# Optimization experiments

Measured on AMD Instinct MI355X. Metric: run time of the kernel, lower is better.

## Reference

```python
"""Hybrid bidirectional encoder block: parallel gated merge of a short gated convolution
mixer and a bidirectional gated DeltaNet linear-attention mixer, with adaLN conditioning.

Inputs:
  x            (BATCH, SEQ, D_MODEL)      residual stream
  c            (BATCH, D_MODEL)           per-sequence conditioning vector
  per-layer parameters stacked on a leading DEPTH axis
Output:
  y            (BATCH, SEQ, D_MODEL)      final-RMSNormed residual stream
"""
import jax, jax.numpy as jnp
from jax import lax
import numpy as np

D_MODEL = 1024
BATCH = 2
SEQ = 8192
DEPTH = 1

D_CONV = D_MODEL
CONV_A_WIDTH = 3
GDN_HEADS = D_MODEL // 128
HEAD_K = 128
HEAD_V = 128
KEY_DIM = GDN_HEADS * HEAD_K
VAL_DIM = GDN_HEADS * HEAD_V
CONV_QKV_WIDTH = 5
N_DIR = 2
CHUNK = 64
NORM_EPS = 1e-6
L2_EPS = 1e-6
SPLITS = (D_CONV, D_CONV, D_CONV, D_CONV,
          KEY_DIM, KEY_DIM, VAL_DIM, VAL_DIM,
          N_DIR * GDN_HEADS, N_DIR * GDN_HEADS,
          D_MODEL, D_MODEL)
N_IN = sum(SPLITS)


def rmsnorm(x, w):
    xf = x.astype(jnp.float32)
    y = xf * lax.rsqrt(jnp.mean(xf * xf, axis=-1, keepdims=True) + NORM_EPS)
    return (y * w.astype(jnp.float32)).astype(x.dtype)


def l2norm(x):
    return x * lax.rsqrt(jnp.sum(x * x, axis=-1, keepdims=True) + L2_EPS)


def dwconv_centred(x, w):
    k = w.shape[0]
    return lax.conv_general_dilated(
        x, w[:, None, :].astype(x.dtype), window_strides=(1,),
        padding=[(k // 2, k // 2)], dimension_numbers=('NWC', 'WIO', 'NWC'),
        feature_group_count=x.shape[-1])


def gated_delta_chunked(q, k, v, g, beta):
    """Gated delta rule S_t = a_t S_{t-1}(I - b_t k_t k_t^T) + b_t v_t k_t^T, o_t = S_t q_t.
    q, k: (B, H, S, dk) l2-normalised; v: (B, H, S, dv); g: (B, H, S) log-decay; beta: (B, H, S).
    Returns (B, H, S, dv). All float32."""
    bsz, nh, slen, dk = q.shape
    dv = v.shape[-1]
    nc = slen // CHUNK
    q = q * (dk ** -0.5)
    q = q.reshape(bsz, nh, nc, CHUNK, dk)
    k = k.reshape(bsz, nh, nc, CHUNK, dk)
    v = v.reshape(bsz, nh, nc, CHUNK, dv)
    beta = beta.reshape(bsz, nh, nc, CHUNK)
    g = jnp.cumsum(g.reshape(bsz, nh, nc, CHUNK), axis=-1)
    idx = jnp.arange(CHUNK)
    incl = idx[:, None] >= idx[None, :]
    strict = idx[:, None] > idx[None, :]
    diff = g[..., :, None] - g[..., None, :]
    decay = jnp.where(incl, jnp.exp(jnp.where(incl, diff, 0.0)), 0.0)
    kk = jnp.einsum('bhnid,bhnjd->bhnij', k, k)
    lower = jnp.where(strict, beta[..., :, None] * kk * decay, 0.0)
    eye = jnp.eye(CHUNK, dtype=q.dtype)
    tmat = lax.linalg.triangular_solve(eye + lower, jnp.broadcast_to(eye, lower.shape),
                                       left_side=True, lower=True, unit_diagonal=True)
    eg = jnp.exp(g)
    u = jnp.einsum('bhnij,bhnjd->bhnid', tmat, v * beta[..., None])
    w = jnp.einsum('bhnij,bhnjd->bhnid', tmat, k * (beta * eg)[..., None])
    a_qk = jnp.einsum('bhnid,bhnjd->bhnij', q, k) * decay
    q_dec = q * eg[..., None]
    g_last = g[..., -1]
    k_dec = k * jnp.exp(g_last[..., None] - g)[..., None]
    gl = jnp.exp(g_last)
    xs = tuple(jnp.moveaxis(t, 2, 0) for t in (q_dec, k_dec, u, w, a_qk, gl))

    def step(state, inp):
        qd, kd, uu, ww, aqk, gll = inp
        v_new = uu - jnp.einsum('bhcd,bhde->bhce', ww, state)
        o = jnp.einsum('bhcd,bhde->bhce', qd, state) + jnp.einsum('bhij,bhje->bhie', aqk, v_new)
        state = state * gll[..., None, None] + jnp.einsum('bhcd,bhce->bhde', kd, v_new)
        return state, o

    state0 = jnp.zeros((bsz, nh, dk, dv), jnp.float32)
    _, o = lax.scan(step, state0, xs)
    return jnp.moveaxis(o, 0, 2).reshape(bsz, nh, slen, dv)


def setup_inputs(seed: int = 0) -> dict:
    key = jax.random.key(seed)
    ks = jax.random.split(key, 16)
    f32 = jnp.float32
    x = jax.random.normal(ks[0], (BATCH, SEQ, D_MODEL), f32)
    c = jax.random.normal(ks[1], (BATCH, D_MODEL), f32)
    w_ada = jax.random.normal(ks[2], (DEPTH, D_MODEL, 3 * D_MODEL), f32) * D_MODEL ** -0.5
    b_ada = jax.random.normal(ks[3], (DEPTH, 3 * D_MODEL), f32) * 0.02
    norm_w = 1.0 + 0.01 * jax.random.normal(ks[4], (DEPTH, D_MODEL), f32)
    w_in = jax.random.normal(ks[5], (DEPTH, D_MODEL, N_IN), f32) * D_MODEL ** -0.5
    conv_a_w = jax.random.normal(ks[6], (DEPTH, CONV_A_WIDTH, D_CONV), f32) * CONV_A_WIDTH ** -0.5
    conv_qkv_w = jax.random.normal(ks[7], (DEPTH, CONV_QKV_WIDTH, 2 * KEY_DIM + VAL_DIM), f32) * CONV_QKV_WIDTH ** -0.5
    a_log = jnp.log(jax.random.uniform(ks[8], (DEPTH, N_DIR, GDN_HEADS), f32, 1.0, 16.0))
    dt = jnp.exp(jax.random.uniform(ks[9], (DEPTH, N_DIR, GDN_HEADS), f32,
                                    float(np.log(1e-3)), float(np.log(1e-1))))
    dt_bias = dt + jnp.log(-jnp.expm1(-dt))
    gdn_norm_w = 1.0 + 0.01 * jax.random.normal(ks[10], (DEPTH, HEAD_V), f32)
    w_pa = jax.random.normal(ks[11], (DEPTH, D_CONV, D_MODEL), f32) * D_CONV ** -0.5
    w_pb = jax.random.normal(ks[12], (DEPTH, VAL_DIM, D_MODEL), f32) * VAL_DIM ** -0.5
    w_o = jax.random.normal(ks[13], (DEPTH, D_MODEL, D_MODEL), f32) * D_MODEL ** -0.5
    final_norm_w = 1.0 + 0.01 * jax.random.normal(ks[14], (D_MODEL,), f32)
    return {"x": x, "c": c, "w_ada": w_ada, "b_ada": b_ada, "norm_w": norm_w, "w_in": w_in,
            "conv_a_w": conv_a_w, "conv_qkv_w": conv_qkv_w, "a_log": a_log, "dt_bias": dt_bias,
            "gdn_norm_w": gdn_norm_w, "w_pa": w_pa, "w_pb": w_pb, "w_o": w_o,
            "final_norm_w": final_norm_w}


def reference(x, c, w_ada, b_ada, norm_w, w_in, conv_a_w, conv_qkv_w, a_log, dt_bias,
              gdn_norm_w, w_pa, w_pb, w_o, final_norm_w):
    bsz, slen, _ = x.shape
    dt_ = x.dtype
    split_pts = [int(p) for p in np.cumsum(SPLITS)[:-1]]
    for l in range(DEPTH):
        mod = jax.nn.silu(c) @ w_ada[l] + b_ada[l]
        shift, scale, gate = jnp.split(mod, 3, axis=-1)
        h = rmsnorm(x, norm_w[l]) * (1.0 + scale[:, None, :]) + shift[:, None, :]

        proj = h @ w_in[l]
        (a_bg, a_cg, a_x, a_z, q, k, v, z_b, a_raw, b_raw,
         gate_a_raw, gate_b_raw) = jnp.split(proj, split_pts, axis=-1)

        ya = a_cg * dwconv_centred(a_bg * a_x, conv_a_w[l])
        ya = ya * jax.nn.silu(a_z)
        ya = ya @ w_pa[l]

        qkv = jax.nn.silu(dwconv_centred(jnp.concatenate([q, k, v], axis=-1), conv_qkv_w[l]))
        q, k, v = jnp.split(qkv, [KEY_DIM, 2 * KEY_DIM], axis=-1)
        q = l2norm(q.astype(jnp.float32).reshape(bsz, slen, GDN_HEADS, HEAD_K))
        k = l2norm(k.astype(jnp.float32).reshape(bsz, slen, GDN_HEADS, HEAD_K))
        v = v.astype(jnp.float32).reshape(bsz, slen, GDN_HEADS, HEAD_V)
        a_raw = a_raw.astype(jnp.float32).reshape(bsz, slen, N_DIR, GDN_HEADS)
        b_raw = b_raw.astype(jnp.float32).reshape(bsz, slen, N_DIR, GDN_HEADS)
        g = -jnp.exp(a_log[l].astype(jnp.float32)) * jax.nn.softplus(a_raw + dt_bias[l].astype(jnp.float32))
        beta = jax.nn.sigmoid(b_raw)
        q2 = jnp.concatenate([q, jnp.flip(q, 1)], axis=2)
        k2 = jnp.concatenate([k, jnp.flip(k, 1)], axis=2)
        v2 = jnp.concatenate([v, jnp.flip(v, 1)], axis=2)
        g2 = jnp.concatenate([g[:, :, 0], jnp.flip(g[:, :, 1], 1)], axis=2)
        b2 = jnp.concatenate([beta[:, :, 0], jnp.flip(beta[:, :, 1], 1)], axis=2)
        o = gated_delta_chunked(jnp.swapaxes(q2, 1, 2), jnp.swapaxes(k2, 1, 2),
                                jnp.swapaxes(v2, 1, 2), jnp.swapaxes(g2, 1, 2),
                                jnp.swapaxes(b2, 1, 2))
        o = o[:, :GDN_HEADS] + jnp.flip(o[:, GDN_HEADS:], axis=2)
        o = jnp.swapaxes(o, 1, 2)
        o = o * lax.rsqrt(jnp.mean(o * o, axis=-1, keepdims=True) + NORM_EPS) * gdn_norm_w[l].astype(jnp.float32)
        z = z_b.astype(jnp.float32).reshape(bsz, slen, GDN_HEADS, HEAD_V)
        yb = (o * jax.nn.silu(z)).reshape(bsz, slen, VAL_DIM).astype(dt_)
        yb = yb @ w_pb[l]

        merged = jax.nn.sigmoid(gate_a_raw) * ya + jax.nn.sigmoid(gate_b_raw) * yb
        x = x + gate[:, None, :] * (merged @ w_o[l])
    return rmsnorm(x, final_norm_w)
```

## Files before the change

kernel.hip:

```cpp
#include <hip/hip_runtime.h>
#include <hip/hip_cooperative_groups.h>
#include <cstdio>
#include <cstdint>
namespace cg = cooperative_groups;

#define DI __device__ __forceinline__
#define PG8_LAS __attribute__((address_space(3)))
typedef unsigned short bf16_t;
typedef short bf16x8 __attribute__((ext_vector_type(8)));
typedef float f32x4 __attribute__((ext_vector_type(4)));
typedef float f32x2 __attribute__((ext_vector_type(2)));
typedef unsigned u32x4 __attribute__((ext_vector_type(4)));
typedef unsigned u32x2 __attribute__((ext_vector_type(2)));

namespace pg8 {
constexpr int BM = 256, BK = 64, HALF = 128, HTB = HALF * BK * 2, STAGE_BYTES = 8 * HTB, NXCD = 8, WGM = 8;
__host__ __device__ __forceinline__ int lds_byte(int r, int c) { const int st = (r >> 4) * 2 + (c >> 5), rr = r & 15, cc = c & 31, ob = rr * 64 + cc * 2; return st * 1024 + (ob ^ (((ob >> 9) & 1) << 5)); }
__host__ __device__ __forceinline__ void stage_rc(int b, int& R, int& C) { const int st = b / 1024, sb = b % 1024, swz = sb ^ (((sb >> 9) & 1) << 5); R = (st >> 1) * 16 + swz / 64; C = (st & 1) * 32 + (swz % 64) / 2; }
__host__ __device__ __forceinline__ int perm32(int rho) { const int n = rho >> 4, i = rho & 15; return 8 * (i >> 2) + 4 * n + (i & 3); }
struct Unit { int pm, pn; };
struct Gemm { const bf16_t* A; const bf16_t* Bt; int M, N, K; };
struct StaticOrder {
    int nM, nN, nwg, G, c;
    __host__ __device__ void init(int M, int N, int G_, int c_) { nM = M / BM; nN = N / BM; nwg = nM * nN; G = G_; c = c_; }
// ... 212 lines not shown
    }
};
struct EpiB {
    static constexpr bool PERM = true, AFTER_DRAIN = false;
    bf16_t* QKV;
    DI void operator()(const f32x4 (&acc)[2][2][4][2], const pg8::Unit& u, int wr, int wc, int fr, int fq) const {
        const int row0 = u.pm * 256 + wr * 64 + fr, pn = u.pn;
        bf16_t* O = QKV + (size_t)(pn >> 2) * (UNIT / 2) + (size_t)(256 * (pn & 3) + 32 * wc + 8 * fq);
#pragma unroll
        for (int ai = 0; ai < 2; ++ai)
#pragma unroll
            for (int m = 0; m < 4; ++m)
#pragma unroll
                for (int bj = 0; bj < 2; ++bj) {
                    const f32x4 v0 = acc[ai][bj][m][0], v1 = acc[ai][bj][m][1];
                    u32x4 w; w.x = cvt_pk_bf16(v0[0], v0[1]); w.y = cvt_pk_bf16(v0[2], v0[3]); w.z = cvt_pk_bf16(v1[0], v1[1]); w.w = cvt_pk_bf16(v1[2], v1[3]);
                    store_wt16(O + (size_t)(row0 + ai * 128 + m * 16) * D + bj * 128, w);
                }
    }
};
struct EpiYa {
    static constexpr bool PERM = true, AFTER_DRAIN = false;
    bf16_t* SGA;
    DI void operator()(const f32x4 (&acc)[2][2][4][2], const pg8::Unit& u, int wr, int wc, int fr, int fq) const {
        const int row0 = u.pm * 256 + wr * 64 + fr; bf16_t* O = SGA + (size_t)(256 * u.pn + 32 * wc + 8 * fq);
#pragma unroll
        for (int ai = 0; ai < 2; ++ai)
#pragma unroll
            for (int m = 0; m < 4; ++m)
#pragma unroll
                for (int bj = 0; bj < 2; ++bj) {
                    u32x4* p = (u32x4*)(O + (size_t)(row0 + ai * 128 + m * 16) * D + bj * 128);
                    const u32x4 s = *p; const f32x4 v0 = acc[ai][bj][m][0], v1 = acc[ai][bj][m][1];
                    u32x4 w; w.x = cvt_pk_bf16(bf_lo(s.x) * v0[0], bf_hi(s.x) * v0[1]); w.y = cvt_pk_bf16(bf_lo(s.y) * v0[2], bf_hi(s.y) * v0[3]);
                    w.z = cvt_pk_bf16(bf_lo(s.z) * v1[0], bf_hi(s.z) * v1[1]); w.w = cvt_pk_bf16(bf_lo(s.w) * v1[2], bf_hi(s.w) * v1[3]);
                    *p = w;
                }
    }
};
struct EpiYb {
    static constexpr bool PERM = true, AFTER_DRAIN = false;
    bf16_t* MA; const bf16_t* SGB;
    DI void operator()(const f32x4 (&acc)[2][2][4][2], const pg8::Unit& u, int wr, int wc, int fr, int fq) const {
        const int row0 = u.pm * 256 + wr * 64 + fr; const size_t c0 = (size_t)(256 * u.pn + 32 * wc + 8 * fq);
#pragma unroll
        for (int ai = 0; ai < 2; ++ai)
#pragma unroll
            for (int m = 0; m < 4; ++m)
#pragma unroll
                for (int bj = 0; bj < 2; ++bj) {
                    const size_t off = (size_t)(row0 + ai * 128 + m * 16) * D + bj * 128 + c0;
                    u32x4* p = (u32x4*)(MA + off); const u32x4 a = *p; const u32x4 s = *(const u32x4*)(SGB + off);
                    const f32x4 v0 = acc[ai][bj][m][0], v1 = acc[ai][bj][m][1];
                    u32x4 w; w.x = cvt_pk_bf16(bf_lo(a.x) + bf_lo(s.x) * v0[0], bf_hi(a.x) + bf_hi(s.x) * v0[1]); w.y = cvt_pk_bf16(bf_lo(a.y) + bf_lo(s.y) * v0[2], bf_hi(a.y) + bf_hi(s.y) * v0[3]);
                    w.z = cvt_pk_bf16(bf_lo(a.z) + bf_lo(s.z) * v1[0], bf_hi(a.z) + bf_hi(s.z) * v1[1]); w.w = cvt_pk_bf16(bf_lo(a.w) + bf_lo(s.w) * v1[2], bf_hi(a.w) + bf_hi(s.w) * v1[3]);
                    store_wt16(p, w);
                }
    }
};
struct EpiOut {
    static constexpr bool PERM = true, AFTER_DRAIN = false;
    const float* X; const float* GATE; float* XN;
    DI void operator()(const f32x4 (&acc)[2][2][4][2], const pg8::Unit& u, int wr, int wc, int fr, int fq) const {
        const int row0 = u.pm * 256 + wr * 64 + fr; const int c0 = 256 * u.pn + 32 * wc + 8 * fq;
        const float* gp = GATE + (size_t)((u.pm * 256) / SEQ) * D + c0;
        f32x4 gt[2][2];
#pragma unroll
        for (int bj = 0; bj < 2; ++bj) { gt[bj][0] = *(const f32x4*)(gp + bj * 128); gt[bj][1] = *(const f32x4*)(gp + bj * 128 + 4); }
#pragma unroll
        for (int ai = 0; ai < 2; ++ai)
#pragma unroll
            for (int m = 0; m < 4; ++m)
#pragma unroll
                for (int bj = 0; bj < 2; ++bj) {
                    const size_t off = (size_t)(row0 + ai * 128 + m * 16) * D + bj * 128 + c0;
                    const f32x4 x0 = *(const f32x4*)(X + off), x1 = *(const f32x4*)(X + off + 4);
                    *(f32x4*)(XN + off) = x0 + gt[bj][0] * acc[ai][bj][m][0]; *(f32x4*)(XN + off + 4) = x1 + gt[bj][1] * acc[ai][bj][m][1];
                }
    }
};

constexpr size_t WS_PCNT = 255 * MiB + 336 * 1024;
constexpr size_t WS_PSS = 255 * MiB + 512 * 1024;
constexpr size_t WS_PCNT2 = 255 * MiB + 352 * 1024;
struct EpiOutFused {
    static constexpr bool PERM = true, AFTER_DRAIN = true;
    const float* X; const float* GATE; const float* FW; float* OUT; float* PSS; unsigned* PCNT;
    DI void operator()(const f32x4 (&)[2][2][4][2], const pg8::Unit&, int, int, int, int) const {}
    DI void fused(f32x4 (&acc)[2][2][4][2], const pg8::Unit& u, int wr, int wc, int fr, int fq, PG8_LAS unsigned char* lds, int wid, int lane) const {
        PG8_LAS float* P = (PG8_LAS float*)lds;
        PG8_LAS float* S = (PG8_LAS float*)(lds + 4096);
        const int row0 = u.pm * 256 + wr * 64 + fr; const int c0 = 256 * u.pn + 32 * wc + 8 * fq;
        const float* gp = GATE + (size_t)((u.pm * 256) / SEQ) * D + c0;
        f32x4 gt[2][2];
#pragma unroll
        for (int bj = 0; bj < 2; ++bj) { gt[bj][0] = *(const f32x4*)(gp + bj * 128); gt[bj][1] = *(const f32x4*)(gp + bj * 128 + 4); }
#pragma unroll
        for (int ai = 0; ai < 2; ++ai)
#pragma unroll
            for (int m = 0; m < 4; ++m) {
                float s = 0.f;
#pragma unroll
                for (int bj = 0; bj < 2; ++bj) {
                    const size_t off = (size_t)(row0 + ai * 128 + m * 16) * D + bj * 128 + c0;
                    const f32x4 v0 = __builtin_nontemporal_load((const f32x4*)(X + off)) + gt[bj][0] * acc[ai][bj][m][0], v1 = __builtin_nontemporal_load((const f32x4*)(X + off + 4)) + gt[bj][1] * acc[ai][bj][m][1];
                    acc[ai][bj][m][0] = v0; acc[ai][bj][m][1] = v1;
                    s += (v0[0] * v0[0] + v0[1] * v0[1]) + (v0[2] * v0[2] + v0[3] * v0[3]) + (v1[0] * v1[0] + v1[1] * v1[1]) + (v1[2] * v1[2] + v1[3] * v1[3]);
                }
                s += __shfl_xor(s, 16); s += __shfl_xor(s, 32);
                if (fq == 0) P[(ai * 128 + wr * 64 + m * 16 + fr) * 4 + wc] = s;
                if (m & 1) __builtin_amdgcn_sched_barrier(0);
            }
        asm volatile("s_waitcnt lgkmcnt(0)" ::: "memory"); __builtin_amdgcn_s_barrier(); asm volatile("" ::: "memory");
        const int row = wid * 32 + (lane & 31);
        if (lane < 32) {
            const float t = (P[row * 4 + 0] + P[row * 4 + 1]) + (P[row * 4 + 2] + P[row * 4 + 3]);
            __hip_atomic_store(PSS + (size_t)(u.pm * 256 + row) * 4 + u.pn, t, __ATOMIC_RELAXED, __HIP_MEMORY_SCOPE_AGENT);
        }
        asm volatile("s_waitcnt vmcnt(0)" ::: "memory");
        if (lane == 0) __hip_atomic_fetch_add(PCNT + 64 * u.pm, 1u, __ATOMIC_RELAXED, __HIP_MEMORY_SCOPE_AGENT);
        if (wid == 0) {
            unsigned sp = 0;
            while ((unsigned)__builtin_amdgcn_readfirstlane(__hip_atomic_load(PCNT + 64 * u.pm, __ATOMIC_RELAXED, __HIP_MEMORY_SCOPE_AGENT)) < 32u) { __builtin_amdgcn_s_sleep(2); if (++sp > (1u << 22)) break; }
            __builtin_amdgcn_fence(__ATOMIC_ACQUIRE, "agent");
        }
        asm volatile("s_waitcnt vmcnt(0) lgkmcnt(0)" ::: "memory"); __builtin_amdgcn_s_barrier(); asm volatile("" ::: "memory");
        if (lane < 32) {
            const float* ps = PSS + (size_t)(u.pm * 256 + row) * 4; float t = 0.f;
#pragma unroll
            for (int k = 0; k < 4; ++k) t += __hip_atomic_load(ps + k, __ATOMIC_RELAXED, __HIP_MEMORY_SCOPE_AGENT);
            S[row] = rsqrtf(t * (1.f / D) + NORM_EPS);
        }
        asm volatile("s_waitcnt vmcnt(0) lgkmcnt(0)" ::: "memory"); __builtin_amdgcn_s_barrier(); asm volatile("" ::: "memory");
        f32x4 fw[2][2];
#pragma unroll
        for (int bj = 0; bj < 2; ++bj) { fw[bj][0] = *(const f32x4*)(FW + c0 + bj * 128); fw[bj][1] = *(const f32x4*)(FW + c0 + bj * 128 + 4); }
#pragma unroll
        for (int ai = 0; ai < 2; ++ai)
#pragma unroll
            for (int m = 0; m < 4; ++m) {
                const float rs = S[ai * 128 + wr * 64 + m * 16 + fr];
#pragma unroll
                for (int bj = 0; bj < 2; ++bj) {
                    const size_t off = (size_t)(row0 + ai * 128 + m * 16) * D + bj * 128 + c0;
                    __builtin_nontemporal_store(acc[ai][bj][m][0] * rs * fw[bj][0], (f32x4*)(OUT + off)); __builtin_nontemporal_store(acc[ai][bj][m][1] * rs * fw[bj][1], (f32x4*)(OUT + off + 4));
                }
            }
    }
};

struct TwoGemmOrder {
    pg8::StaticOrder so;
    DI bool next(int i, pg8::Unit& u) const { if (i >= 2) return false; if (!so.next(0, u)) return false; if (i == 1) { u.pm += 256; u.pn += 4; } return true; }
    DI void a_ready(const pg8::Unit&) const {}
    DI void done(const pg8::Unit&) const {}
};
struct EpiYaYb {
    static constexpr bool PERM = true, AFTER_DRAIN = false;
    bf16_t* MA; const bf16_t* SGB;
    DI void operator()(const f32x4 (&acc)[2][2][4][2], const pg8::Unit& u, int wr, int wc, int fr, int fq) const {
        if (u.pn < 4) { EpiYa e{MA}; e(acc, u, wr, wc, fr, fq); }
        else { EpiYb e{MA, SGB}; pg8::Unit v; v.pm = u.pm - 256; v.pn = u.pn - 4; e(acc, v, wr, wc, fr, fq); }
    }
};

DI void p0_transpose_item(const float* W, int N, bf16_t* WT, int rg, int kg, int lane, bool is_win) {
// ... 117 lines not shown
#pragma unroll
        for (int t16 = 0; t16 < 16; ++t16) {
            const int tt = 16 * hf + t16, t = t_base + tt;
            float q0 = 0.f, q1 = 0.f, k0 = 0.f, k1 = 0.f, v0 = 0.f, v1 = 0.f;
#pragma unroll
            for (int j = 0; j < 5; ++j) { q0 += wq[j].x * bf_lo(rq[t16 + j]); q1 += wq[j].y * bf_hi(rq[t16 + j]); k0 += wk[j].x * bf_lo(rk[t16 + j]); k1 += wk[j].y * bf_hi(rk[t16 + j]); v0 += wv[j].x * bf_lo(rv[t16 + j]); v1 += wv[j].y * bf_hi(rv[t16 + j]); }
            q0 = siluf_(q0); q1 = siluf_(q1); k0 = siluf_(k0); k1 = siluf_(k1); v0 = siluf_(v0); v1 = siluf_(v1);
            const float rq_ = rsqrtf(wave_sum(q0 * q0 + q1 * q1) + L2_EPS) * 0.08838834764831845f, rk_ = rsqrtf(wave_sum(k0 * k0 + k1 * k1) + L2_EPS);
            q0 *= rq_; q1 *= rq_; k0 *= rk_; k1 *= rk_;
            const size_t ro = (rb + t) * D;
            *(unsigned*)(Qn + ro + pcol) = cvt_pk_bf16(q0, q1); *(unsigned*)(Kn + ro + pcol) = cvt_pk_bf16(k0, k1); *(unsigned*)(Vc + ro + col) = cvt_pk_bf16(v0, v1);
        }
    }
    { const int i = lane & 31, dir = lane >> 5; const size_t row = rb + t_base + i; const float* AB = (const float*)(ws + WS_AB);
      const float a_raw = AB[row * 32 + dir * 8 + h], b_raw = AB[row * 32 + 16 + dir * 8 + h];
      const float g = -__expf(p.in[8][dir * 8 + h]) * softplusf_(a_raw + p.in[9][dir * 8 + h]);
      ((float*)(ws + WS_G))[row * 16 + dir * 8 + h] = g; ((float*)(ws + WS_BETA))[row * 16 + dir * 8 + h] = sigmoidf_(b_raw); }
}
DI void naive_scan(const Params& p, float* ldsw, int task, int lane) {
    unsigned char* ws = p.ws;
    const bf16_t* Qn = (const bf16_t*)(ws + 4 * UNIT); const bf16_t* Kn = (const bf16_t*)(ws + 5 * UNIT); const bf16_t* Vc = (const bf16_t*)p.out;
    const float* G = (const float*)(ws + WS_G); const float* BE = (const float*)(ws + WS_BETA);
    const int chain = task >> 1, b = chain >> 4, dir = (chain >> 3) & 1, h = chain & 7, e = (task & 1) * 64 + lane;
    bf16_t* O = (dir ? (bf16_t*)(p.out) + (size_t)M * D : (bf16_t*)(ws + 3 * UNIT));
    float* kb = ldsw; float* qb = ldsw + 128;
    float P[128];
#pragma unroll
    for (int d = 0; d < 128; ++d) P[d] = 0.f;
    for (int n = 0; n < SEQ; ++n) {
        const int t = dir ? SEQ - 1 - n : n; const size_t row = (size_t)b * SEQ + t;
        const unsigned ku = *(const unsigned*)(Kn + row * D + h * 128 + 2 * lane), qu = *(const unsigned*)(Qn + row * D + h * 128 + 2 * lane);
        const float v = bf1(Vc[row * D + h * 128 + e]); const float al = __expf(G[row * 16 + dir * 8 + h]), be = BE[row * 16 + dir * 8 + h];
        kb[2 * lane] = bf_lo(ku); kb[2 * lane + 1] = bf_hi(ku); qb[2 * lane] = bf_lo(qu); qb[2 * lane + 1] = bf_hi(qu);
        asm volatile("s_waitcnt lgkmcnt(0)" ::: "memory");
        float sk = 0.f;
#pragma unroll
        for (int d4 = 0; d4 < 32; ++d4) { if ((d4 & 3) == 0) __builtin_amdgcn_sched_barrier(0); const f32x4 k4 = *(const f32x4*)(kb + 4 * d4); sk += P[4 * d4] * k4.x + P[4 * d4 + 1] * k4.y + P[4 * d4 + 2] * k4.z + P[4 * d4 + 3] * k4.w; }
        const float vn = be * (v - al * sk); float o = 0.f;
#pragma unroll
        for (int d4 = 0; d4 < 32; ++d4) { if ((d4 & 3) == 0) __builtin_amdgcn_sched_barrier(0); const f32x4 k4 = *(const f32x4*)(kb + 4 * d4), q4 = *(const f32x4*)(qb + 4 * d4);
            P[4 * d4] = al * P[4 * d4] + k4.x * vn; P[4 * d4 + 1] = al * P[4 * d4 + 1] + k4.y * vn; P[4 * d4 + 2] = al * P[4 * d4 + 2] + k4.z * vn; P[4 * d4 + 3] = al * P[4 * d4 + 3] + k4.w * vn;
            o += P[4 * d4] * q4.x + P[4 * d4 + 1] * q4.y + P[4 * d4 + 2] * q4.z + P[4 * d4 + 3] * q4.w; }
        O[row * D + h * 128 + e] = (bf16_t)(cvt_pk_bf16(o, 0.f) & 0xffffu);
        asm volatile("s_waitcnt lgkmcnt(0)" ::: "memory");
    }
}
DI void ya_acc(float (&acc)[8], const u32x4& pv, const f32x4& wa, const f32x4& wb) {
    acc[0] += wa.x * bf_lo(pv.x); acc[1] += wa.y * bf_hi(pv.x); acc[2] += wa.z * bf_lo(pv.y); acc[3] += wa.w * bf_hi(pv.y);
    acc[4] += wb.x * bf_lo(pv.z); acc[5] += wb.y * bf_hi(pv.z); acc[6] += wb.z * bf_lo(pv.w); acc[7] += wb.w * bf_hi(pv.w);
}
DI void phase7(const Params& p, int gw, int NGW, int lane, int gtid, int NGT) {
    unsigned char* ws = p.ws;
    const bf16_t* Pb = (const bf16_t*)(ws + 1 * UNIT); bf16_t* R = (bf16_t*)(ws + 2 * UNIT); const float* cw = p.in[6];
    for (int it = gtid; it < (M / 4) * 128; it += NGT) {
        const int row0 = (it >> 7) * 4, c8 = (it & 127) * 8, t0 = row0 & (SEQ - 1);
        const u32x4 z = (u32x4){0u, 0u, 0u, 0u};
        u32x4 pv[6], rv[4];
        { const u32x4 t_ = *(const u32x4*)(Pb + (size_t)(t0 > 0 ? row0 - 1 : row0) * D + c8); pv[0] = t0 > 0 ? t_ : z; }
#pragma unroll
        for (int j = 0; j < 4; ++j) { pv[j + 1] = *(const u32x4*)(Pb + (size_t)(row0 + j) * D + c8); rv[j] = *(const u32x4*)(R + (size_t)(row0 + j) * D + c8); }
        { const u32x4 t_ = *(const u32x4*)(Pb + (size_t)(t0 + 4 < SEQ ? row0 + 4 : row0) * D + c8); pv[5] = t0 + 4 < SEQ ? t_ : z; }
        f32x4 wa[3], wb[3];
#pragma unroll
        for (int j = 0; j < 3; ++j) { wa[j] = *(const f32x4*)(cw + j * D + c8); wb[j] = *(const f32x4*)(cw + j * D + c8 + 4); }
#pragma unroll
        for (int j = 0; j < 4; ++j) {
            float acc[8] = {0.f, 0.f, 0.f, 0.f, 0.f, 0.f, 0.f, 0.f};
            ya_acc(acc, pv[j], wa[0], wb[0]); ya_acc(acc, pv[j + 1], wa[1], wb[1]); ya_acc(acc, pv[j + 2], wa[2], wb[2]);
            u32x4 o; const u32x4 r = rv[j];
            o.x = cvt_pk_bf16(bf_lo(r.x) * acc[0], bf_hi(r.x) * acc[1]); o.y = cvt_pk_bf16(bf_lo(r.y) * acc[2], bf_hi(r.y) * acc[3]);
            o.z = cvt_pk_bf16(bf_lo(r.z) * acc[4], bf_hi(r.z) * acc[5]); o.w = cvt_pk_bf16(bf_lo(r.w) * acc[6], bf_hi(r.w) * acc[7]);
            *(u32x4*)(R + (size_t)(row0 + j) * D + c8) = o;
        }
    }
    const bf16_t* Of = (const bf16_t*)(ws + 3 * UNIT); const bf16_t* Ob = (const bf16_t*)p.out + (size_t)M * D; bf16_t* SZ = (bf16_t*)(ws + 6 * UNIT);
    const f32x4 g0 = *(const f32x4*)(p.in[10] + (lane & 15) * 8), g1 = *(const f32x4*)(p.in[10] + (lane & 15) * 8 + 4);
    for (int rp = gw; rp < M / 2; rp += NGW) {
        u32x4 a[4], bb[4], zz[4];
#pragma unroll
        for (int u = 0; u < 4; ++u) { const size_t off = (size_t)(rp * 2 + (u >> 1)) * D + (u & 1) * 512 + lane * 8;
            a[u] = __builtin_nontemporal_load((const u32x4*)(Of + off)); bb[u] = __builtin_nontemporal_load((const u32x4*)(Ob + off)); zz[u] = __builtin_nontemporal_load((const u32x4*)(SZ + off)); }
#pragma unroll
        for (int u = 0; u < 4; ++u) { const size_t off = (size_t)(rp * 2 + (u >> 1)) * D + (u & 1) * 512 + lane * 8;
            float o[8];
            o[0] = bf_lo(a[u].x) + bf_lo(bb[u].x); o[1] = bf_hi(a[u].x) + bf_hi(bb[u].x); o[2] = bf_lo(a[u].y) + bf_lo(bb[u].y); o[3] = bf_hi(a[u].y) + bf_hi(bb[u].y);
            o[4] = bf_lo(a[u].z) + bf_lo(bb[u].z); o[5] = bf_hi(a[u].z) + bf_hi(bb[u].z); o[6] = bf_lo(a[u].w) + bf_lo(bb[u].w); o[7] = bf_hi(a[u].w) + bf_hi(bb[u].w);
            float ss = 0.f;
#pragma unroll
            for (int j = 0; j < 8; ++j) ss += o[j] * o[j];
            ss = row16_sum(ss);
            const float rs = rsqrtf(ss * (1.f / 128.f) + NORM_EPS);
            u32x4 w;
            w.x = cvt_pk_bf16(o[0] * rs * g0.x * bf_lo(zz[u].x), o[1] * rs * g0.y * bf_hi(zz[u].x)); w.y = cvt_pk_bf16(o[2] * rs * g0.z * bf_lo(zz[u].y), o[3] * rs * g0.w * bf_hi(zz[u].y));
            w.z = cvt_pk_bf16(o[4] * rs * g1.x * bf_lo(zz[u].z), o[5] * rs * g1.y * bf_hi(zz[u].z)); w.w = cvt_pk_bf16(o[6] * rs * g1.z * bf_lo(zz[u].w), o[7] * rs * g1.w * bf_hi(zz[u].w));
            *(u32x4*)(SZ + off) = w;
        }
    }
}
DI void phase10(const Params& p, int gw, int NGW, int lane) {
    const float* XN = (const float*)(p.ws + 0 * UNIT); const float* fw = p.in[14];
    f32x4 w[4];
#pragma unroll
    for (int j = 0; j < 4; ++j) w[j] = *((const f32x4*)fw + lane + 64 * j);
    for (int m = gw; m < M; m += NGW) {
        const f32x4* xr = (const f32x4*)(XN + (size_t)m * D) + lane; f32x4 v[4]; float s = 0.f;
#pragma unroll
        for (int j = 0; j < 4; ++j) { v[j] = xr[64 * j]; s += (v[j].x * v[j].x + v[j].y * v[j].y) + (v[j].z * v[j].z + v[j].w * v[j].w); }
        const float rstd = rsqrtf(wave_sum(s) * (1.f / D) + NORM_EPS);
        f32x4* o = (f32x4*)(p.out + (size_t)m * D) + lane;
#pragma unroll
        for (int j = 0; j < 4; ++j) o[64 * j] = v[j] * rstd * w[j];
    }
}
#define MFMA16(a, b, c) __builtin_amdgcn_mfma_f32_16x16x32_bf16((a), (b), (c), 0, 0, 0)
DI void chunk_prep_item(const Params& p, float* Lm, int item, int lane) {
    unsigned char* ws = p.ws;
    const bf16_t* Qn = (const bf16_t*)(ws + 4 * UNIT); const bf16_t* Kn = (const bf16_t*)(ws + 5 * UNIT);
    bf16_t* TF = (bf16_t*)(ws + 1 * UNIT) + (size_t)item * 4096; bf16_t* AF = (bf16_t*)(ws + 2 * UNIT) + (size_t)item * 4096;
    float* csc = (float*)(ws + WS_CSC) + (size_t)item * 192;
    const int c = item & 127, h = (item >> 7) & 7, dir = (item >> 10) & 1, b = item >> 11;
    const size_t rb = (size_t)b * SEQ + c * 64; const int il = lane & 15, q = lane >> 4;
    const int tl = dir ? 63 - lane : lane;
    const float g = ((const float*)(ws + WS_G))[(rb + tl) * 16 + dir * 8 + h], be = ((const float*)(ws + WS_BETA))[(rb + tl) * 16 + dir * 8 + h];
    float gc = g;
#pragma unroll
    for (int o = 1; o < 64; o <<= 1) { const float v = __shfl_up(gc, o); if (lane >= o) gc += v; }
    const float gl = __shfl(gc, 63);
    csc[tl] = __expf(gc); csc[64 + tl] = be; csc[128 + tl] = __expf(gl - gc);
    float gcr[4][4], ber[4][4], gcc[4];
#pragma unroll
    for (int t = 0; t < 4; ++t) { gcc[t] = __shfl(gc, 16 * t + il);
#pragma unroll
        for (int r = 0; r < 4; ++r) { gcr[t][r] = __shfl(gc, 16 * t + 4 * q + r); ber[t][r] = __shfl(be, 16 * t + 4 * q + r); } }
    bf16x8 Kf[4][4];
#pragma unroll
    for (int rt = 0; rt < 4; ++rt) { const int ip = 16 * rt + il; const size_t ro = (rb + (dir ? 63 - ip : ip)) * D + h * 128 + 8 * q;
#pragma unroll
        for (int ks = 0; ks < 4; ++ks) Kf[rt][ks] = *(const bf16x8*)(Kn + ro + 32 * ks); }
#pragma unroll
    for (int it = 0; it < 4; ++it)
#pragma unroll
        for (int jt = 0; jt <= it; ++jt) {
            f32x4 acc = {0.f, 0.f, 0.f, 0.f};
#pragma unroll
            for (int ks = 0; ks < 4; ++ks) acc = MFMA16(Kf[it][ks], Kf[jt][ks], acc);
#pragma unroll
            for (int r = 0; r < 4; ++r) { const int ip = 16 * it + 4 * q + r, jp = 16 * jt + il;
                Lm[ip * 64 + jp] = ip > jp ? ber[it][r] * acc[r] * __expf(gcr[it][r] - gcc[jt]) : 0.f; }
        }
    __builtin_amdgcn_sched_barrier(0);
    bf16x8 Qnext[4];
    { const int ip = il; const size_t ro = (rb + (dir ? 63 - ip : ip)) * D + h * 128 + 8 * q;
#pragma unroll
      for (int ks = 0; ks < 4; ++ks) Qnext[ks] = *(const bf16x8*)(Qn + ro + 32 * ks); }
#pragma unroll
    for (int mt = 0; mt < 4; ++mt) {
        bf16x8 Qf[4];
#pragma unroll
        for (int ks = 0; ks < 4; ++ks) Qf[ks] = Qnext[ks];
        if (mt < 3) { const int ip = 16 * (mt + 1) + il; const size_t ro = (rb + (dir ? 63 - ip : ip)) * D + h * 128 + 8 * q;
#pragma unroll
          for (int ks = 0; ks < 4; ++ks) Qnext[ks] = *(const bf16x8*)(Qn + ro + 32 * ks); }
#pragma unroll
        for (int ks2 = 0; ks2 < 2; ++ks2) {
            float vals[8];
#pragma unroll
// ... 292 lines not shown
    return b;
}
__device__ __forceinline__ void xcd_barrier_complete(unsigned* bar, unsigned x, unsigned& nloc, unsigned& nx) {
    const unsigned G = gridDim.x * gridDim.y * gridDim.z;
    unsigned sum, cnt, mine, sp = 0u;
    for (;;) {
        sum = 0u; cnt = 0u; mine = 0u;
#pragma unroll
        for (unsigned j = 0; j < 16; ++j) { const unsigned c = xb_ld(&bar[XB_XCNT(j)]); sum += c; cnt += (c > 0u) ? 1u : 0u; mine = (j == x) ? c : mine; }
        if (sum == G) break;
        __builtin_amdgcn_s_sleep(1);
        if ((++sp & 255u) == 0u) { if (xb_ld(&bar[XB_TMO])) break; if (sp > XB_SPIN_CAP) { atomicAdd(&bar[XB_TMO], 1u); break; } }
    }
    nloc = mine > 0u ? mine : 1u; nx = cnt > 0u ? cnt : 1u;
}

__device__ __forceinline__ void xcd_barrier(const XcdBarrier& b) {
    asm volatile("s_waitcnt vmcnt(0)" ::: "memory");
    __syncthreads();
    if (threadIdx.x == 0) {
        unsigned* bar = b.bar;
        __builtin_amdgcn_s_waitcnt(0);
        unsigned nloc = b.st[0], nx = b.st[1];
        if (nloc == 0u) { xcd_barrier_complete(bar, b.x, nloc, nx); b.st[0] = nloc; b.st[1] = nx; }
        const unsigned old = xb_add(&bar[XB_XSUB(b.x)], 1u);
        const unsigned gen = old / nloc;
        if (old + 1u == (gen + 1u) * nloc) {
            __builtin_amdgcn_fence(__ATOMIC_RELEASE, "agent");
            asm volatile("s_waitcnt vmcnt(0)" ::: "memory");
            const unsigned og = xb_add(&bar[XB_TOP], 1u);
            const unsigned tg = og / nx;
            if (og + 1u == (tg + 1u) * nx) xb_add(&bar[XB_TOPGEN], 1u);
            else XB_SPIN(xb_ld(&bar[XB_TOPGEN]) == tg, bar);
            __builtin_amdgcn_fence(__ATOMIC_ACQUIRE, "agent");
            xb_add(&bar[XB_XGEN(b.x)], 1u);
            asm volatile("s_waitcnt vmcnt(0)" ::: "memory");
        } else {
            XB_SPIN(xb_ld(&bar[XB_XGEN(b.x)]) == gen, bar);
            __builtin_amdgcn_fence(__ATOMIC_ACQUIRE, "agent");
            asm volatile("s_waitcnt vmcnt(0)" ::: "memory");
        }
    }
    __syncthreads();
}


constexpr size_t WS_BAR = 255 * MiB + 320 * 1024;
DI int fresh_tid() { int t = threadIdx.x; asm volatile("" : "+v"(t)); return t; }
#define IDS const int tid = fresh_tid(), lane = tid & 63, wave = __builtin_amdgcn_readfirstlane(tid >> 6); const int G = gridDim.x, bx = blockIdx.x; \
    const int gw = bx * NWAVES + wave, NGW = G * NWAVES, gtid = bx * NTHREADS + tid, NGT = G * NTHREADS; (void)lane; (void)gw; (void)NGW; (void)gtid; (void)NGT; (void)wave;
__global__ void __launch_bounds__(NTHREADS, 2) fwd_kernel(Params p) {
    extern __shared__ __attribute__((aligned(16))) unsigned char lds[];
    cg::grid_group grid = cg::this_grid();
    PG8_LAS unsigned char* ldsl = (PG8_LAS unsigned char*)lds;
    if (threadIdx.x < 4) ((PG8_LAS unsigned*)(ldsl + (LDS_BYTES - 256)))[threadIdx.x] = 0u;
    __syncthreads();
    const XcdBarrier bar = xcd_barrier_post((unsigned*)(PP().ws + WS_BAR), (volatile PG8_LAS unsigned*)(ldsl + (LDS_BYTES - 256)));

    { IDS phase0(PP(), gw, NGW, lane); }
    if (PP().ws == nullptr) grid.sync();
    xcd_barrier(bar);
    { IDS phase1(PP(), (float*)lds, gw, NGW, lane, tid); }
    xcd_barrier(bar);
    {
        const Params q = PP(); unsigned char* ws = q.ws; bf16_t* WIN = (bf16_t*)(ws + WS_WIN); const int G = gridDim.x, bx = blockIdx.x;
        pg8::Gemm g{(const bf16_t*)(ws + 0 * UNIT), WIN + (size_t)ROWS_A * D, M, NB_TILES * 256, D}; pg8::StaticOrder S; S.init(M, NB_TILES * 256, G, bx);
        EpiB E{(bf16_t*)(ws + 1 * UNIT)};
        pg8::gemm_phase<EpiB, pg8::StaticOrder, true, true>(ldsl, g, S, E);
    }
    { IDS for (int it = gw; it < M / 16; it += NGW) ab_item(PP(), it, lane); }
    xcd_barrier(bar);
    { IDS for (int it = gw; it < 4096; it += NGW) phase3_item(PP(), it, lane); }
    xcd_barrier(bar);
    { IDS for (int it = gw; it < 4096; it += NGW) chunk_prep_item(PP(), (float*)(lds + wave * 16384), it, lane); }
    xcd_barrier(bar);
    for (int tk = blockIdx.x; tk < 256; tk += gridDim.x) { const int t2 = fresh_tid(); scan_task(PP(), ldsl, (tk & 7) + 8 * (tk >> 6), (tk >> 3) & 7, t2, __builtin_amdgcn_readfirstlane(t2 >> 6), t2 & 63); __syncthreads(); }
    xcd_barrier(bar);
    {
        const Params q = PP(); unsigned char* ws = q.ws; bf16_t* WIN = (bf16_t*)(ws + WS_WIN); const int G = gridDim.x, bx = blockIdx.x;
        pg8::Gemm g{(const bf16_t*)(ws + 0 * UNIT), WIN, M, NA_TILES * 256, D}; pg8::StaticOrder S; S.init(M, NA_TILES * 256, G, bx);
        EpiA E{(bf16_t*)(ws + 1 * UNIT), (bf16_t*)(ws + 4 * UNIT)};
        pg8::gemm_phase<EpiA, pg8::StaticOrder, true, true>(ldsl, g, S, E);
    }
    xcd_barrier(bar);
    { IDS phase7(PP(), gw, NGW, lane, gtid, NGT); }
    xcd_barrier(bar);
    if (gridDim.x == 256) {
        const Params q = PP(); unsigned char* ws = q.ws; const int G = gridDim.x, bx = blockIdx.x;
        static_assert(6 * UNIT - 2 * UNIT == (size_t)256 * 256 * D * 2 && WS_WPB - WS_WPA == (size_t)4 * 256 * D * 2, "TwoGemmOrder address arithmetic");
        TwoGemmOrder S; S.so.init(M, D, G, bx);
        pg8::Gemm g{(const bf16_t*)(ws + 2 * UNIT), (const bf16_t*)(ws + WS_WPA), M, D, D}; EpiYaYb E{(bf16_t*)(ws + 4 * UNIT), (const bf16_t*)(ws + 5 * UNIT)};
        pg8::gemm_phase<EpiYaYb, TwoGemmOrder, true, true>(ldsl, g, S, E);
    } else {
        const Params q = PP(); unsigned char* ws = q.ws; const int G = gridDim.x, bx = blockIdx.x;
        pg8::StaticOrder S; S.init(M, D, G, bx);
        { pg8::Gemm g{(const bf16_t*)(ws + 2 * UNIT), (const bf16_t*)(ws + WS_WPA), M, D, D}; EpiYa E{(bf16_t*)(ws + 4 * UNIT)};
          pg8::gemm_phase<EpiYa, pg8::StaticOrder, true, true>(ldsl, g, S, E); }
        { pg8::Gemm g{(const bf16_t*)(ws + 6 * UNIT), (const bf16_t*)(ws + WS_WPB), M, D, D}; EpiYb E{(bf16_t*)(ws + 4 * UNIT), (const bf16_t*)(ws + 5 * UNIT)};
          pg8::gemm_phase<EpiYb, pg8::StaticOrder, true, true>(ldsl, g, S, E); }
    }
    if (gridDim.x == 256) {
        pg8::StaticOrder S; S.init(M, D, (int)gridDim.x, (int)blockIdx.x); pg8::Unit u; (void)S.next(0, u);
        unsigned* cnt = (unsigned*)(PP().ws + WS_PCNT2) + 64 * u.pm;
        asm volatile("s_waitcnt vmcnt(0)" ::: "memory");
        __syncthreads();
        if (threadIdx.x == 0) __hip_atomic_fetch_add(cnt, 1u, __ATOMIC_RELAXED, __HIP_MEMORY_SCOPE_AGENT);
        if (threadIdx.x < 64) {
            unsigned sp = 0;
            while ((unsigned)__builtin_amdgcn_readfirstlane(__hip_atomic_load(cnt, __ATOMIC_RELAXED, __HIP_MEMORY_SCOPE_AGENT)) < 4u) { __builtin_amdgcn_s_sleep(2); if (++sp > (1u << 22)) break; }
            __builtin_amdgcn_fence(__ATOMIC_ACQUIRE, "agent");
        }
        asm volatile("s_waitcnt vmcnt(0) lgkmcnt(0)" ::: "memory");
        __syncthreads();
    } else {
        xcd_barrier(bar);
    }
    if (gridDim.x == 256) {
        const Params q = PP(); unsigned char* ws = q.ws; const int G = gridDim.x, bx = blockIdx.x;
        pg8::Gemm g{(const bf16_t*)(ws + 4 * UNIT), (const bf16_t*)(ws + WS_WO), M, D, D}; pg8::StaticOrder S; S.init(M, D, G, bx);
        EpiOutFused E{q.in[0], (const float*)(ws + WS_MODF), q.in[14], q.out, (float*)(ws + WS_PSS), (unsigned*)(ws + WS_PCNT)};
        pg8::gemm_phase<EpiOutFused, pg8::StaticOrder, true, true>(ldsl, g, S, E);
    } else {
        {
            const Params q = PP(); unsigned char* ws = q.ws; const int G = gridDim.x, bx = blockIdx.x;
            pg8::Gemm g{(const bf16_t*)(ws + 4 * UNIT), (const bf16_t*)(ws + WS_WO), M, D, D}; pg8::StaticOrder S; S.init(M, D, G, bx);
            EpiOut E{q.in[0], (const float*)(ws + WS_MODF), (float*)(ws + 0 * UNIT)};
            pg8::gemm_phase<EpiOut, pg8::StaticOrder, true, true>(ldsl, g, S, E);
        }
        xcd_barrier(bar);
        { IDS phase10(PP(), gw, NGW, lane); }
    }
}

extern "C" void kernel_launch(void* const* d_in, const int* in_sizes, int n_in, void* d_out, int out_size, void* d_ws, size_t ws_size, hipStream_t stream) {
    static int grid = 0;
    if (grid == 0) {
        int dev = 0, cus = 0, per_cu = 0;
        if (n_in != 15 || out_size != M * D || ws_size < 256 * MiB) { fprintf(stderr, "kernel_launch: unexpected shapes (n_in %d out %d ws %zu)\n", n_in, out_size, ws_size); grid = -1; return; }
        hipGetDevice(&dev); hipDeviceGetAttribute(&cus, hipDeviceAttributeMultiprocessorCount, dev);
        if (hipFuncSetAttribute((const void*)fwd_kernel, hipFuncAttributeMaxDynamicSharedMemorySize, LDS_BYTES) != hipSuccess) { fprintf(stderr, "kernel_launch: hipFuncSetAttribute failed\n"); grid = -1; return; }
        hipOccupancyMaxActiveBlocksPerMultiprocessor(&per_cu, (const void*)fwd_kernel, NTHREADS, LDS_BYTES);
        if (per_cu < 1) { fprintf(stderr, "kernel_launch: occupancy query says %d blocks/CU\n", per_cu); per_cu = 1; }
        (void)hipGetLastError();
        grid = cus;
    }
    if (grid < 0) return;
    if (hipMemsetAsync((char*)d_ws + WS_BAR, 0, 49152, stream) != hipSuccess) { fprintf(stderr, "kernel_launch: memset of barrier words failed\n"); return; }
    Params p{};
    for (int i = 0; i < 15; ++i) p.in[i] = (const float*)d_in[i];
    p.out = (float*)d_out; p.ws = (unsigned char*)d_ws;
    void* args[] = {&p};
    hipError_t e = hipLaunchCooperativeKernel((const void*)fwd_kernel, dim3(grid), dim3(NTHREADS), args, LDS_BYTES, stream);
    if (e != hipSuccess) fprintf(stderr, "cooperative launch failed: %s (grid %d)\n", hipGetErrorString(e), grid);
}
```

Before: 797.7 us.

## Replace grid barrier before phase7 with per-panel neighbour counters

```diff
diff --git a/kernel.hip b/kernel.hip
--- a/kernel.hip
+++ b/kernel.hip
@@ -318,6 +318,7 @@
 
 constexpr size_t WS_PCNT = 255 * MiB + 336 * 1024;
 constexpr size_t WS_PSS = 255 * MiB + 512 * 1024;
+constexpr size_t WS_PCNT3 = 255 * MiB + 368 * 1024;
 constexpr size_t WS_PCNT2 = 255 * MiB + 352 * 1024;
 struct EpiOutFused {
     static constexpr bool PERM = true, AFTER_DRAIN = true;
@@ -601,6 +602,56 @@
             a[u] = __builtin_nontemporal_load((const u32x4*)(Of + off)); bb[u] = __builtin_nontemporal_load((const u32x4*)(Ob + off)); zz[u] = __builtin_nontemporal_load((const u32x4*)(SZ + off)); }
 #pragma unroll
         for (int u = 0; u < 4; ++u) { const size_t off = (size_t)(rp * 2 + (u >> 1)) * D + (u & 1) * 512 + lane * 8;
+            float o[8];
+            o[0] = bf_lo(a[u].x) + bf_lo(bb[u].x); o[1] = bf_hi(a[u].x) + bf_hi(bb[u].x); o[2] = bf_lo(a[u].y) + bf_lo(bb[u].y); o[3] = bf_hi(a[u].y) + bf_hi(bb[u].y);
+            o[4] = bf_lo(a[u].z) + bf_lo(bb[u].z); o[5] = bf_hi(a[u].z) + bf_hi(bb[u].z); o[6] = bf_lo(a[u].w) + bf_lo(bb[u].w); o[7] = bf_hi(a[u].w) + bf_hi(bb[u].w);
+            float ss = 0.f;
+#pragma unroll
+            for (int j = 0; j < 8; ++j) ss += o[j] * o[j];
+            ss = row16_sum(ss);
+            const float rs = rsqrtf(ss * (1.f / 128.f) + NORM_EPS);
+            u32x4 w;
+            w.x = cvt_pk_bf16(o[0] * rs * g0.x * bf_lo(zz[u].x), o[1] * rs * g0.y * bf_hi(zz[u].x)); w.y = cvt_pk_bf16(o[2] * rs * g0.z * bf_lo(zz[u].y), o[3] * rs * g0.w * bf_hi(zz[u].y));
+            w.z = cvt_pk_bf16(o[4] * rs * g1.x * bf_lo(zz[u].z), o[5] * rs * g1.y * bf_hi(zz[u].z)); w.w = cvt_pk_bf16(o[6] * rs * g1.z * bf_lo(zz[u].w), o[7] * rs * g1.w * bf_hi(zz[u].w));
+            *(u32x4*)(SZ + off) = w;
+        }
+    }
+}
+DI void phase7_panel(const Params& p, int pm, int pn, int tid, int lane, int wave) {
+    unsigned char* ws = p.ws;
+    const bf16_t* Pb = (const bf16_t*)(ws + 1 * UNIT); bf16_t* R = (bf16_t*)(ws + 2 * UNIT); const float* cw = p.in[6];
+#pragma unroll 1
+    for (int i = 0; i < 4; ++i) {
+        const int it = tid + NTHREADS * i; const int row0 = 256 * pm + 4 * (it >> 5), c8 = 256 * pn + 8 * (it & 31), t0 = row0 & (SEQ - 1);
+        const u32x4 z = (u32x4){0u, 0u, 0u, 0u};
+        u32x4 pv[6], rv[4];
+        { const u32x4 t_ = *(const u32x4*)(Pb + (size_t)(t0 > 0 ? row0 - 1 : row0) * D + c8); pv[0] = t0 > 0 ? t_ : z; }
+#pragma unroll
+        for (int j = 0; j < 4; ++j) { pv[j + 1] = *(const u32x4*)(Pb + (size_t)(row0 + j) * D + c8); rv[j] = *(const u32x4*)(R + (size_t)(row0 + j) * D + c8); }
+        { const u32x4 t_ = *(const u32x4*)(Pb + (size_t)(t0 + 4 < SEQ ? row0 + 4 : row0) * D + c8); pv[5] = t0 + 4 < SEQ ? t_ : z; }
+        f32x4 wa[3], wb[3];
+#pragma unroll
+        for (int j = 0; j < 3; ++j) { wa[j] = *(const f32x4*)(cw + j * D + c8); wb[j] = *(const f32x4*)(cw + j * D + c8 + 4); }
+#pragma unroll
+        for (int j = 0; j < 4; ++j) {
+            float acc[8] = {0.f, 0.f, 0.f, 0.f, 0.f, 0.f, 0.f, 0.f};
+            ya_acc(acc, pv[j], wa[0], wb[0]); ya_acc(acc, pv[j + 1], wa[1], wb[1]); ya_acc(acc, pv[j + 2], wa[2], wb[2]);
+            u32x4 o; const u32x4 r = rv[j];
+            o.x = cvt_pk_bf16(bf_lo(r.x) * acc[0], bf_hi(r.x) * acc[1]); o.y = cvt_pk_bf16(bf_lo(r.y) * acc[2], bf_hi(r.y) * acc[3]);
+            o.z = cvt_pk_bf16(bf_lo(r.z) * acc[4], bf_hi(r.z) * acc[5]); o.w = cvt_pk_bf16(bf_lo(r.w) * acc[6], bf_hi(r.w) * acc[7]);
+            *(u32x4*)(R + (size_t)(row0 + j) * D + c8) = o;
+        }
+    }
+    const bf16_t* Of = (const bf16_t*)(ws + 3 * UNIT); const bf16_t* Ob = (const bf16_t*)p.out + (size_t)M * D; bf16_t* SZ = (bf16_t*)(ws + 6 * UNIT);
+    const f32x4 g0 = *(const f32x4*)(p.in[10] + (lane & 15) * 8), g1 = *(const f32x4*)(p.in[10] + (lane & 15) * 8 + 4);
+#pragma unroll 1
+    for (int i = 0; i < 4; ++i) {
+        u32x4 a[4], bb[4], zz[4];
+#pragma unroll
+        for (int u = 0; u < 4; ++u) { const size_t off = (size_t)(256 * pm + 32 * wave + 8 * i + 2 * u + (lane >> 5)) * D + 256 * pn + (lane & 31) * 8;
+            a[u] = __builtin_nontemporal_load((const u32x4*)(Of + off)); bb[u] = __builtin_nontemporal_load((const u32x4*)(Ob + off)); zz[u] = __builtin_nontemporal_load((const u32x4*)(SZ + off)); }
+#pragma unroll
+        for (int u = 0; u < 4; ++u) { const size_t off = (size_t)(256 * pm + 32 * wave + 8 * i + 2 * u + (lane >> 5)) * D + 256 * pn + (lane & 31) * 8;
             float o[8];
             o[0] = bf_lo(a[u].x) + bf_lo(bb[u].x); o[1] = bf_hi(a[u].x) + bf_hi(bb[u].x); o[2] = bf_lo(a[u].y) + bf_lo(bb[u].y); o[3] = bf_hi(a[u].y) + bf_hi(bb[u].y);
             o[4] = bf_lo(a[u].z) + bf_lo(bb[u].z); o[5] = bf_hi(a[u].z) + bf_hi(bb[u].z); o[6] = bf_lo(a[u].w) + bf_lo(bb[u].w); o[7] = bf_hi(a[u].w) + bf_hi(bb[u].w);
@@ -1059,8 +1110,26 @@
         EpiA E{(bf16_t*)(ws + 1 * UNIT), (bf16_t*)(ws + 4 * UNIT)};
         pg8::gemm_phase<EpiA, pg8::StaticOrder, true, true>(ldsl, g, S, E);
     }
-    xcd_barrier(bar);
-    { IDS phase7(PP(), gw, NGW, lane, gtid, NGT); }
+    if (gridDim.x == 256) {
+        IDS
+        pg8::StaticOrder S7; S7.init(M, D, G, bx); pg8::Unit u7; (void)S7.next(0, u7);
+        unsigned* cntA = (unsigned*)(PP().ws + WS_PCNT3);
+        asm volatile("s_waitcnt vmcnt(0)" ::: "memory");
+        __syncthreads();
+        if (threadIdx.x == 0) __hip_atomic_fetch_add(cntA + 64 * u7.pm, 1u, __ATOMIC_RELAXED, __HIP_MEMORY_SCOPE_AGENT);
+        if (threadIdx.x < 64) {
+            const int plo = u7.pm > 0 ? u7.pm - 1 : 0, phi = u7.pm < 63 ? u7.pm + 1 : 63;
+            for (int pp = plo; pp <= phi; ++pp) { unsigned sp = 0;
+                while ((unsigned)__builtin_amdgcn_readfirstlane(__hip_atomic_load(cntA + 64 * pp, __ATOMIC_RELAXED, __HIP_MEMORY_SCOPE_AGENT)) < 4u) { __builtin_amdgcn_s_sleep(2); if (++sp > (1u << 22)) break; } }
+            __builtin_amdgcn_fence(__ATOMIC_ACQUIRE, "agent");
+        }
+        asm volatile("s_waitcnt vmcnt(0) lgkmcnt(0)" ::: "memory");
+        __syncthreads();
+        phase7_panel(PP(), u7.pm, u7.pn, tid, lane, wave);
+    } else {
+        xcd_barrier(bar);
+        { IDS phase7(PP(), gw, NGW, lane, gtid, NGT); }
+    }
     xcd_barrier(bar);
     if (gridDim.x == 256) {
         const Params q = PP(); unsigned char* ws = q.ws; const int G = gridDim.x, bx = blockIdx.x;
@@ -1122,7 +1191,7 @@
         grid = cus;
     }
     if (grid < 0) return;
-    if (hipMemsetAsync((char*)d_ws + WS_BAR, 0, 49152, stream) != hipSuccess) { fprintf(stderr, "kernel_launch: memset of barrier words failed\n"); return; }
+    if (hipMemsetAsync((char*)d_ws + WS_BAR, 0, 65536, stream) != hipSuccess) { fprintf(stderr, "kernel_launch: memset of barrier words failed\n"); return; }
     Params p{};
     for (int i = 0; i < 15; ++i) p.in[i] = (const float*)d_in[i];
     p.out = (float*)d_out; p.ws = (unsigned char*)d_ws;
```

Result: no change. 796.0 us (-0.2%).
